# Optimization experiments

Measured on AMD Instinct MI355X. Metric: run time of the kernel, lower is better.

Reference implementation:

```python
import jax, jax.numpy as jnp
from jax import lax
import numpy as np

D_MODEL = 1024
BATCH = 8
SEQ = 2048
DEPTH = 4

GRID_W = 64
CTX_LEN = 256
N_MOD = 6
MLA_H = 4
MLA_NOPE = 64
MLA_ROPE = 32
MLA_V = 64
MLA_Q_LORA = 256
MLA_KV_LORA = 128
Q_BLOCK = 128
ROPE_THETA = 10000.0
NA_H = 4
NA_D = 64
NA_W = NA_H * NA_D
NA_ROWS = 8
NA_COLS = 16
DN_H = 4
DN_D = 128
DN_W = DN_H * DN_D
DN_CONV = 5
DN_CHUNK = 64
DN_PROJ = 4 * DN_W + 4 * DN_H
IN_W = MLA_Q_LORA + MLA_KV_LORA + MLA_ROPE + 3 * NA_W + DN_PROJ
MIX_W = MLA_H * MLA_V + NA_W + DN_W
FFN_HIDDEN = -(-8 * D_MODEL // (3 * 256)) * 256
EPS = 1e-6


def rms_norm(x, g):
    xf = x.astype(jnp.float32)
    y = xf * lax.rsqrt(jnp.mean(xf * xf, axis=-1, keepdims=True) + EPS)
    return (y * g.astype(jnp.float32)).astype(x.dtype)


def l2_norm(x):
    xf = x.astype(jnp.float32)
    return xf * lax.rsqrt(jnp.sum(xf * xf, axis=-1, keepdims=True) + EPS)


def modulate(h, shift, scale):
    return h * (1 + scale) + shift


def split_in(p):
    sizes = [MLA_Q_LORA, MLA_KV_LORA, MLA_ROPE, NA_W, NA_W, NA_W, DN_PROJ]
    offs = [int(o) for o in np.cumsum(sizes)[:-1]]
    return jnp.split(p, offs, axis=-1)


def axial_rope_tables(n_tok):
    t = jnp.arange(n_tok)
    pos = jnp.stack([t // GRID_W, t % GRID_W], axis=-1).astype(jnp.float32)
    n_freq = MLA_ROPE // 4
    inv = jnp.power(ROPE_THETA, -jnp.arange(n_freq, dtype=jnp.float32) / n_freq)
    ang = pos[:, :, None] * inv
    return jnp.cos(ang), jnp.sin(ang)


def apply_axial_rope(x, cos, sin):
    B, T, H, R = x.shape
    xa = x.astype(jnp.float32).reshape(B, T, H, 2, 2, R // 4)
    x1, x2 = xa[..., 0, :], xa[..., 1, :]
    c, s = cos[None, :, None], sin[None, :, None]
    y = jnp.stack([x1 * c - x2 * s, x1 * s + x2 * c], axis=-2)
    return y.reshape(B, T, H, R).astype(x.dtype)


def softmax_attention(q, k, v, scale):
    s = jnp.einsum('bqhd,bkhd->bhqk', q, k).astype(jnp.float32) * scale
    p = jax.nn.softmax(s, axis=-1).astype(v.dtype)
    return jnp.einsum('bhqk,bkhd->bqhd', p, v)


def blocked_attention(q, k, v, scale):
    B, T, H, d = q.shape
    nb = T // Q_BLOCK
    qb = q.reshape(B, nb, Q_BLOCK, H, d).transpose(1, 0, 2, 3, 4)
    out = lax.map(lambda blk: softmax_attention(blk, k, v, scale), qb)
    return out.transpose(1, 0, 2, 3, 4).reshape(B, T, H, v.shape[-1])


def mla_mixer(q_c, kv_c, k_pe, cq_c, ckv_c, ck_pe, g_q, g_kv, w_q_up, w_kv_up, cos, sin, need_ctx):
    B, T, _ = q_c.shape
    scale = (MLA_NOPE + MLA_ROPE) ** -0.5

    def q_heads(qc):
        return (rms_norm(qc, g_q) @ w_q_up).reshape(qc.shape[0], qc.shape[1], MLA_H, MLA_NOPE + MLA_ROPE)

    def kv_heads(kvc, pe):
        kv = (rms_norm(kvc, g_kv) @ w_kv_up).reshape(kvc.shape[0], kvc.shape[1], MLA_H, MLA_NOPE + MLA_V)
        pe = jnp.broadcast_to(pe, kv.shape[:3] + (MLA_ROPE,))
        return jnp.concatenate([kv[..., :MLA_NOPE], pe], axis=-1), kv[..., MLA_NOPE:]

    q = q_heads(q_c)
    q = jnp.concatenate([q[..., :MLA_NOPE], apply_axial_rope(q[..., MLA_NOPE:], cos, sin)], axis=-1)
    k, v = kv_heads(kv_c, apply_axial_rope(k_pe[:, :, None, :], cos, sin))
    ck, cv = kv_heads(ckv_c, ck_pe[:, :, None, :])
    keys = jnp.concatenate([ck, k], axis=1)
    vals = jnp.concatenate([cv, v], axis=1)
    out = blocked_attention(q, keys, vals, scale).reshape(B, T, MLA_H * MLA_V)
    if not need_ctx:
        return out, None
    cq = q_heads(cq_c)
    c_out = softmax_attention(cq, ck, cv, scale).reshape(cq.shape[0], cq.shape[1], MLA_H * MLA_V)
    return out, c_out


def na_mixer(q, k, v, cq, ck, cv, rel_bias, need_ctx):
    B, T, _ = q.shape
    rows = T // GRID_W
    kh = min(NA_ROWS, rows)
    heads = lambda t: t.reshape(t.shape[0], t.shape[1], NA_H, NA_D)
    q, k, v, cq, ck, cv = heads(q), heads(k), heads(v), heads(cq), heads(ck), heads(cv)
    grid = lambda t: t.reshape(B, rows, GRID_W, NA_H, NA_D)
    qg, kg, vg = grid(q), grid(k), grid(v)
    r = jnp.arange(rows)
    row_idx = jnp.clip(r - kh // 2, 0, rows - kh)[:, None] + jnp.arange(kh)[None, :]
    kb, vb = kg[:, row_idx], vg[:, row_idx]
    col = jnp.arange(GRID_W)
    col_start = jnp.clip(col - NA_COLS // 2, 0, GRID_W - NA_COLS)
    col_ok = (col[None, :] >= col_start[:, None]) & (col[None, :] < col_start[:, None] + NA_COLS)
    dr_i = row_idx - r[:, None] + NA_ROWS - 1
    dc_i = jnp.clip(col[None, :] - col[:, None] + NA_COLS - 1, 0, 2 * NA_COLS - 2)
    bias = rel_bias[:, dr_i[:, None, :, None], dc_i[None, :, None, :]].astype(jnp.float32)
    scale = NA_D ** -0.5
    s_loc = jnp.einsum('brqhd,brjkhd->bhrqjk', qg, kb).astype(jnp.float32) * scale + bias
    s_loc = jnp.where(col_ok[:, None, :], s_loc, -jnp.inf).reshape(B, NA_H, rows, GRID_W, kh * GRID_W)
    s_ctx = jnp.einsum('brqhd,bchd->bhrqc', qg, ck).astype(jnp.float32) * scale
    p = jax.nn.softmax(jnp.concatenate([s_loc, s_ctx], axis=-1), axis=-1).astype(v.dtype)
    p_loc = p[..., :kh * GRID_W].reshape(B, NA_H, rows, GRID_W, kh, GRID_W)
    p_ctx = p[..., kh * GRID_W:]
    o = (jnp.einsum('bhrqjk,brjkhd->brqhd', p_loc, vb)
         + jnp.einsum('bhrqc,bchd->brqhd', p_ctx, cv)).reshape(B, T, NA_W)
    if not need_ctx:
        return o, None
    c_out = softmax_attention(cq, ck, cv, scale).reshape(cq.shape[0], cq.shape[1], NA_W)
    return o, c_out


def centred_depthwise_conv(x, w):
    K = w.shape[0]
    return lax.conv_general_dilated(x, w[:, None, :], window_strides=(1,), padding=[(K // 2, K // 2)],
                                    dimension_numbers=('NWC', 'WIO', 'NWC'), feature_group_count=x.shape[-1])


def chunk_gated_delta_rule(q, k, v, g, beta, state, with_out):
    f32 = jnp.float32
    B, T, H, dk = q.shape
    dv = v.shape[-1]
    N = T // DN_CHUNK

    def blocks(t):
        t = t.astype(f32).reshape((B, N, DN_CHUNK, H) + t.shape[3:])
        return jnp.moveaxis(t, 3, 1)

    q = blocks(q) * dk ** -0.5
    k, v, g, beta = blocks(k), blocks(v), blocks(g), blocks(beta)
    gc = jnp.cumsum(g, axis=-1)
    idx = jnp.arange(DN_CHUNK)
    lower = idx[:, None] >= idx[None, :]
    strict = idx[:, None] > idx[None, :]
    decay = jnp.exp(jnp.where(lower, gc[..., :, None] - gc[..., None, :], -jnp.inf))
    kb = k * beta[..., None]
    L = jnp.where(strict, jnp.einsum('bhnid,bhnjd->bhnij', kb, k) * decay, 0.0)
    eye = jnp.eye(DN_CHUNK, dtype=f32)
    tinv = lax.linalg.triangular_solve(L + eye, jnp.broadcast_to(eye, L.shape), left_side=True,
                                       lower=True, unit_diagonal=True)
    u = tinv @ (v * beta[..., None])
    w = tinv @ (kb * jnp.exp(gc)[..., None])
    k_tail = k * jnp.exp(gc[..., -1:] - gc)[..., None]
    g_last = jnp.exp(gc[..., -1])
    mv = lambda t: jnp.moveaxis(t, 2, 0)
    xs = (mv(u), mv(w), mv(k_tail), mv(g_last))
    if with_out:
        q_dec = q * jnp.exp(gc)[..., None]
        a_intra = jnp.einsum('bhnid,bhnjd->bhnij', q, k) * decay
        xs = xs + (mv(q_dec), mv(a_intra))

    def step(S, xn):
        v_new = xn[0] - xn[1] @ S
        S_new = S * xn[3][..., None, None] + jnp.swapaxes(xn[2], -1, -2) @ v_new
        if with_out:
            return S_new, xn[4] @ S + xn[5] @ v_new
        return S_new, None

    S, o = lax.scan(step, state.astype(f32), xs)
    if with_out:
        o = o.transpose(1, 0, 3, 2, 4).reshape(B, T, H, dv)
    return o, S


def gated_deltanet_mixer(p, pc, conv_w, a_log, dt_bias, g_out, need_ctx):
    def prep(t):
        B, T, _ = t.shape
        qkv = jax.nn.silu(centred_depthwise_conv(t[..., :3 * DN_W], conv_w))
        q, k, v = [s.reshape(B, T, DN_H, DN_D) for s in jnp.split(qkv, 3, axis=-1)]
        a = t[..., 4 * DN_W:4 * DN_W + 2 * DN_H].reshape(B, T, 2, DN_H).astype(jnp.float32)
        b = t[..., 4 * DN_W + 2 * DN_H:].reshape(B, T, 2, DN_H).astype(jnp.float32)
        g = -jnp.exp(a_log.astype(jnp.float32)) * jax.nn.softplus(a + dt_bias.astype(jnp.float32))
        return l2_norm(q), l2_norm(k), v, g, jax.nn.sigmoid(b)

    def direction(seq, d):
        q, k, v, g, beta = seq
        f = (lambda t: jnp.flip(t, axis=1)) if d == 1 else (lambda t: t)
        return f(q), f(k), f(v), f(g[:, :, d]), f(beta[:, :, d])

    lat, cseq = prep(p), prep(pc)
    B = p.shape[0]
    o_lat, o_ctx = 0.0, 0.0
    for d in range(2):
        s0 = jnp.zeros((B, DN_H, DN_D, DN_D), jnp.float32)
        oc, s_ctx = chunk_gated_delta_rule(*direction(cseq, d), s0, need_ctx)
        ol, _ = chunk_gated_delta_rule(*direction(lat, d), s_ctx, True)
        o_lat = o_lat + (jnp.flip(ol, axis=1) if d == 1 else ol)
        if need_ctx:
            o_ctx = o_ctx + (jnp.flip(oc, axis=1) if d == 1 else oc)

    def out_gate(o, t):
        z = t[..., 3 * DN_W:4 * DN_W].reshape(o.shape).astype(jnp.float32)
        return (rms_norm(o, g_out) * jax.nn.silu(z)).reshape(o.shape[0], o.shape[1], DN_W).astype(t.dtype)

    return out_gate(o_lat, p), (out_gate(o_ctx, pc) if need_ctx else None)


def swiglu(h, w_gate, w_up, w_down):
    return (jax.nn.silu(h @ w_gate) * (h @ w_up)) @ w_down


def setup_inputs(seed: int = 0) -> dict:
    key = jax.random.key(seed)
    ks = jax.random.split(key, 24)
    nrm = lambda k, shape, s: jax.random.normal(k, shape, jnp.float32) * s
    gain = lambda k, shape: 1.0 + 0.1 * jax.random.normal(k, shape, jnp.float32)
    dt = jnp.exp(jax.random.uniform(ks[15], (DEPTH, 2, DN_H), jnp.float32, np.log(1e-3), np.log(1e-1)))
    return {
        "x": nrm(ks[0], (BATCH, SEQ, D_MODEL), 1.0),
        "c": nrm(ks[1], (BATCH, D_MODEL), 1.0),
        "ctx": nrm(ks[2], (BATCH, CTX_LEN, D_MODEL), 1.0),
        "c_ctx": nrm(ks[3], (D_MODEL,), 1.0),
        "w_ada": nrm(ks[4], (DEPTH, D_MODEL, N_MOD * D_MODEL), 0.5 * D_MODEL ** -0.5),
        "b_ada": nrm(ks[5], (DEPTH, N_MOD * D_MODEL), 0.01),
        "g_mix": gain(ks[6], (DEPTH, D_MODEL)),
        "w_in": nrm(ks[7], (DEPTH, D_MODEL, IN_W), D_MODEL ** -0.5),
# ... rest of the reference not shown
```

## Files before the change

### kernel.hip

```cpp
#include <hip/hip_runtime.h>
#include <hip/hip_bf16.h>
#include <hip/hip_cooperative_groups.h>
#include <cstdio>
namespace cg = cooperative_groups;

#define DEVI __device__ __forceinline__
typedef unsigned short bf16_t;
typedef short bf16x8 __attribute__((ext_vector_type(8)));
typedef float f32x16 __attribute__((ext_vector_type(16)));

constexpr int M_LAT = 16384, M_CTX = 2048, M_ALL = 18432;
constexpr int DM = 1024, INW = 3248, INWP = 3328, FFN = 2816;
constexpr int C_MQ = 0, C_MKV = 256, C_MPE = 384, C_NQ = 416, C_NK = 672, C_NV = 928, C_DN = 1184;
constexpr int C_DZ = C_DN + 1536, C_DA = C_DN + 2048;

constexpr size_t OFF_WIN = 0;
constexpr size_t OFF_WOUT = OFF_WIN + (size_t)INWP * 1024 * 2;
constexpr size_t OFF_WGU = OFF_WOUT + (size_t)1024 * 1024 * 2;
constexpr size_t OFF_WDN = OFF_WGU + (size_t)2 * FFN * 1024 * 2;
constexpr size_t OFF_WQUP = OFF_WDN + (size_t)1024 * FFN * 2;
constexpr size_t OFF_WKVUP = OFF_WQUP + (size_t)384 * 256 * 2;
constexpr size_t OFF_MOD = OFF_WKVUP + (size_t)512 * 128 * 2;
constexpr size_t OFF_ROPE = OFF_MOD + (size_t)4 * 9 * 6144 * 4;
constexpr size_t OFF_X = OFF_ROPE + (size_t)2048 * 16 * 2 * 4;
// ... 118 lines not shown
      b.st[1] = nx;
    }
    const unsigned old = xb_add(&bar[XB_XSUB(b.x)], 1u);
    const unsigned gen = old / nloc;
    if (old + 1u == (gen + 1u) * nloc) {
      __builtin_amdgcn_fence(__ATOMIC_RELEASE, "agent");
      asm volatile("s_waitcnt vmcnt(0)" ::: "memory");
      const unsigned og = xb_add(&bar[XB_TOP], 1u);
      const unsigned tg = og / nx;
      if (og + 1u == (tg + 1u) * nx) xb_add(&bar[XB_TOPGEN], 1u);
      else XB_SPIN(xb_ld(&bar[XB_TOPGEN]) == tg, bar);
      __builtin_amdgcn_fence(__ATOMIC_ACQUIRE, "agent");
      xb_add(&bar[XB_XGEN(b.x)], 1u);
      asm volatile("s_waitcnt vmcnt(0)" ::: "memory");
    } else {
      XB_SPIN(xb_ld(&bar[XB_XGEN(b.x)]) == gen, bar);
      __builtin_amdgcn_fence(__ATOMIC_ACQUIRE, "agent");
      asm volatile("s_waitcnt vmcnt(0)" ::: "memory");
    }
  }
  __syncthreads();
}

__device__ void phase0(const Params& p, char* smem) {
  const int tid = otid(), nb = gridDim.x, bid = blockIdx.x;
  {
    float4* X4 = (float4*)(p.ws + OFF_X);
    const float4* x4 = (const float4*)p.x;
    const float4* c4 = (const float4*)p.ctx;
    const size_t n1 = (size_t)M_LAT * 256, n2 = (size_t)M_CTX * 256;
    for (size_t i = (size_t)bid * 256 + tid; i < n1 + n2; i += (size_t)nb * 256) X4[i] = i < n1 ? x4[i] : c4[i - n1];
  }
  {
    float* rc = (float*)(p.ws + OFF_ROPE);
    float* rs = rc + 2048 * 16;
    for (int i = bid * 256 + tid; i < 2048 * 16; i += nb * 256) {
      int t = i >> 4, a = (i >> 3) & 1, j = i & 7;
      float pos = a ? (float)(t & 63) : (float)(t >> 6);
      float inv = powf(10000.f, -(float)j / 8.f);
      float ang = pos * inv;
      rc[i] = cosf(ang);
      rs[i] = sinf(ang);
    }
  }
  float* sc = (float*)smem;
  float* red = sc + 9 * 1024;
  float* MOD = (float*)(p.ws + OFF_MOD);
  bool loaded = false;
  for (int it = bid; it < 4 * 96; it += nb) {
    if (!loaded) {
      for (int i = tid; i < 9 * 1024; i += 256) {
        float v = i < 8192 ? p.c[i] : p.c_ctx[i - 8192];
        sc[i] = silu_f(v);
      }
      __syncthreads();
      loaded = true;
    }
    const int l = it / 96, n0 = (it % 96) * 64;
    const int cc = tid & 63, kg = tid >> 6;
    const float* w = p.w_ada + (size_t)l * 1024 * 6144 + n0 + cc;
    float acc[9];
#pragma unroll
    for (int b = 0; b < 9; ++b) acc[b] = 0.f;
    for (int k = kg * 256; k < kg * 256 + 256; ++k) {
      float wv = w[(size_t)k * 6144];
#pragma unroll
      for (int b = 0; b < 9; ++b) acc[b] += sc[b * 1024 + k] * wv;
    }
#pragma unroll
    for (int b = 0; b < 9; ++b) red[(kg * 9 + b) * 64 + cc] = acc[b];
    __syncthreads();
    for (int i = tid; i < 9 * 64; i += 256) {
      int b = i >> 6, c2 = i & 63;
      float s = red[(0 * 9 + b) * 64 + c2] + red[(1 * 9 + b) * 64 + c2] + red[(2 * 9 + b) * 64 + c2] +
                red[(3 * 9 + b) * 64 + c2];
      MOD[(size_t)(l * 9 + b) * 6144 + n0 + c2] = s + p.b_ada[l * 6144 + n0 + c2];
    }
    __syncthreads();
  }
}

__device__ void convT_tile(const float* __restrict__ src, int K, int N, bf16_t* __restrict__ dst, int mode,
                           const float* __restrict__ gs, int kt, int nt, float* tl) {
  const int tid = otid();
  const int k0 = kt * 64, n0 = nt * 64;
  __syncthreads();
#pragma unroll 4
  for (int i = 0; i < 16; ++i) {
    int kk = i * 4 + (tid >> 6), nn = tid & 63;
    float v = 0.f;
    if (n0 + nn < N) v = src[(size_t)(k0 + kk) * N + n0 + nn];
    if (gs) v *= gs[k0 + kk];
    tl[kk * 65 + nn] = v;
  }
  __syncthreads();
#pragma unroll 2
  for (int i = 0; i < 8; ++i) {
    int nn = i * 8 + (tid >> 5), kk = (tid & 31) * 2;
    unsigned pk = pack2(tl[kk * 65 + nn], tl[(kk + 1) * 65 + nn]);
    int n = n0 + nn;
    int drow = mode == 0 ? n : ((n >> 5) * 64 + (n & 31) + (mode == 2 ? 32 : 0));
    *(unsigned*)(dst + (size_t)drow * K + k0 + kk) = pk;
  }
}

__device__ void norm_rows(const float* __restrict__ X, bf16_t* __restrict__ H, const float* __restrict__ g,
                          const float* __restrict__ modl, int shift_i, int scale_i, int item) {
  const int w = otid() >> 6, lane = otid() & 63;
  const int row = item * 4 + w;
  const float4* xr = (const float4*)(X + (size_t)row * 1024);
  float4 v[4];
  float ss = 0.f;
#pragma unroll
  for (int i = 0; i < 4; ++i) {
    v[i] = xr[lane + 64 * i];
    ss += v[i].x * v[i].x + v[i].y * v[i].y + v[i].z * v[i].z + v[i].w * v[i].w;
  }
  ss = wave_sum(ss);
  const float r = rsqrtf(ss * (1.f / 1024.f) + 1e-6f);
  const int b = row < M_LAT ? (row >> 11) : 8;
  const float4* sh = (const float4*)(modl + b * 6144 + shift_i * 1024);
  const float4* sl = (const float4*)(modl + b * 6144 + scale_i * 1024);
  const float4* g4 = (const float4*)g;
#pragma unroll
  for (int i = 0; i < 4; ++i) {
    int c4 = lane + 64 * i;
    float4 gg = g4[c4], s4 = sh[c4], l4 = sl[c4];
    float y0 = v[i].x * r * gg.x * (1.f + l4.x) + s4.x;
    float y1 = v[i].y * r * gg.y * (1.f + l4.y) + s4.y;
    float y2 = v[i].z * r * gg.z * (1.f + l4.z) + s4.z;
    float y3 = v[i].w * r * gg.w * (1.f + l4.w) + s4.w;
    uint2 pk;
    pk.x = pack2(y0, y1);
// ... 1 lines not shown
    *(uint2*)(H + (size_t)row * 1024 + c4 * 4) = pk;
  }
}

__device__ void conv_item_late(const Params& p, int l, int i, float* tl) {
  bf16_t* Wout = (bf16_t*)(p.ws + OFF_WOUT);
  bf16_t* Wgu = (bf16_t*)(p.ws + OFF_WGU);
  bf16_t* Wdn = (bf16_t*)(p.ws + OFF_WDN);
  const float* src;
  bf16_t* dst;
  int K, N, mode = 0, ntn;
  if (i < 256) {
    src = p.w_out + (size_t)l * 1024 * 1024; K = 1024; N = 1024; dst = Wout; ntn = 16;
  } else if (i < 960) {
    i -= 256; src = p.w_gate + (size_t)l * 1024 * FFN; K = 1024; N = FFN; dst = Wgu; ntn = 44; mode = 1;
  } else if (i < 1664) {
    i -= 960; src = p.w_up + (size_t)l * 1024 * FFN; K = 1024; N = FFN; dst = Wgu; ntn = 44; mode = 2;
  } else {
    i -= 1664; src = p.w_down + (size_t)l * FFN * 1024; K = FFN; N = 1024; dst = Wdn; ntn = 16;
  }
  convT_tile(src, K, N, dst, mode, nullptr, i / ntn, i % ntn, tl);
}
constexpr int N_CONV_LATE = 256 + 3 * 704;

__device__ void phaseA(const Params& p, int l, char* smem) {
  const int nb = gridDim.x, bid = blockIdx.x;
  float* tl = (float*)smem;
  bf16_t* Win = (bf16_t*)(p.ws + OFF_WIN);
  bf16_t* Wq = (bf16_t*)(p.ws + OFF_WQUP);
  bf16_t* Wkv = (bf16_t*)(p.ws + OFF_WKVUP);
  constexpr int T0 = 16 * 52, T5 = T0 + 24, T6 = T5 + 16;
  constexpr int NORM_ITEMS = M_ALL / 4;
  for (int it = bid; it < T6 + NORM_ITEMS; it += nb) {
    if (it < T6) {
      const float* src;
      const float* gs = nullptr;
      bf16_t* dst;
      int K, N, ntn, i;
      if (it < T0) {
        i = it; src = p.w_in + (size_t)l * 1024 * INW; K = 1024; N = INW; dst = Win; ntn = 52;
      } else if (it < T5) {
        i = it - T0; src = p.w_qup + (size_t)l * 256 * 384; K = 256; N = 384; dst = Wq; ntn = 6; gs = p.g_q + l * 256;
      } else {
        i = it - T5; src = p.w_kvup + (size_t)l * 128 * 512; K = 128; N = 512; dst = Wkv; ntn = 8; gs = p.g_kv + l * 128;
      }
      convT_tile(src, K, N, dst, 0, gs, i / ntn, i % ntn, tl);
    } else {
      norm_rows((const float*)(p.ws + OFF_X), (bf16_t*)(p.ws + OFF_HM), p.g_mix + l * 1024,
                (const float*)(p.ws + OFF_MOD) + (size_t)l * 9 * 6144, 0, 1, it - T6);
    }
  }
}

DEVI void tile_map(int it, int NT, int& mt, int& nt) {
  const int xcd = it & 7, idx = it >> 3;
  const int per_group = 8 * NT;
  const int g = idx / per_group, r = idx - g * per_group;
  const int gs = min(8, 18 - 8 * g);
  mt = xcd * 18 + g * 8 + r % gs;
  nt = r / gs;
}

enum { EPI_P = 0, EPI_QUP = 1, EPI_KVUP = 2, EPI_RES = 3, EPI_GU = 4 };

template <int EPI>
__device__ void gemm_tile(const Params& p, int l, const bf16_t* __restrict__ A, int lda,
                          const bf16_t* __restrict__ BT, int K, int m0, int n0, int gate_i, char* smem) {
  constexpr int STAGE = 2 * 128 * 72;
  bf16_t* sbase = (bf16_t*)smem;
  float* rsv = (float*)(smem + 2 * STAGE * 2);
  const int tid = otid(), lane = tid & 63, w = tid >> 6, wm = w >> 1, wn = w & 1;
  const int lr = tid >> 3, lc = (tid & 7) * 8;
  __syncthreads();
  if (EPI == EPI_QUP || EPI == EPI_KVUP) {
    const int row = tid >> 1, hf = tid & 1;
    const int n8 = K / 16;
    const uint4* ap = (const uint4*)(A + (size_t)(m0 + row) * lda + hf * (K / 2));
    float ss = 0.f;
    for (int i = 0; i < n8; ++i) {
      uint4 u = ap[i];
      float a0 = bflo(u.x), a1 = bfhi(u.x), a2 = bflo(u.y), a3 = bfhi(u.y), a4 = bflo(u.z), a5 = bfhi(u.z),
            a6 = bflo(u.w), a7 = bfhi(u.w);
// ... 154 lines not shown
#pragma unroll
        for (int g = 0; g < 4; ++g) {
          const int row0 = rbase + mt * 32 + 8 * g;
          int bb, key0;
          if (row0 < M_LAT) { bb = row0 >> 11; key0 = 256 + (row0 & 2047); }
          else { bb = (row0 - M_LAT) >> 8; key0 = (row0 - M_LAT) & 255; }
          float v0 = acc[mt][nt][4 * g + 0] * rsv[row0 - m0 + 0];
          float v1 = acc[mt][nt][4 * g + 1] * rsv[row0 - m0 + 1];
          float v2 = acc[mt][nt][4 * g + 2] * rsv[row0 - m0 + 2];
          float v3 = acc[mt][nt][4 * g + 3] * rsv[row0 - m0 + 3];
          if (cc < 64) {
            bf16_t* kp = KA + ((size_t)(bb * 4 + h) * 2304 + key0) * 96 + cc;
            kp[0] = f2bf(v0); kp[96] = f2bf(v1); kp[192] = f2bf(v2); kp[288] = f2bf(v3);
          } else {
            uint2 u;
            u.x = pack2(v0, v1);
            u.y = pack2(v2, v3);
            *(uint2*)(VT + ((size_t)(bb * 4 + h) * 64 + (cc - 64)) * 2304 + key0) = u;
          }
        }
      }
  } else if (EPI == EPI_RES) {
    float* X = (float*)(p.ws + OFF_X);
    const float* modl = (const float*)(p.ws + OFF_MOD) + (size_t)l * 9 * 6144 + gate_i * 1024;
#pragma unroll
    for (int mt = 0; mt < 2; ++mt)
#pragma unroll
      for (int nt = 0; nt < 2; ++nt)
#pragma unroll
        for (int r = 0; r < 16; ++r) {
          int row = rbase + mt * 32 + (r & 3) + 8 * (r >> 2);
          int col = cbase + nt * 32 + ci;
          int b = row < M_LAT ? (row >> 11) : 8;
          float g = modl[b * 6144 + col];
          size_t idx = (size_t)row * 1024 + col;
          X[idx] = X[idx] + g * acc[mt][nt][r];
        }
  } else if (EPI == EPI_GU) {
    bf16_t* ACT = (bf16_t*)(p.ws + OFF_P);
#pragma unroll
    for (int mt = 0; mt < 2; ++mt)
#pragma unroll
      for (int r = 0; r < 16; ++r) {
        int row = rbase + mt * 32 + (r & 3) + 8 * (r >> 2);
        float gt = acc[mt][0][r], up = acc[mt][1][r];
        float a = silu_f(gt) * up;
        ACT[(size_t)row * FFN + (cbase >> 6) * 32 + ci] = f2bf(a);
      }
  }
}

template <int EPI>
__device__ void gemm_wide(const Params& p, int l, const bf16_t* __restrict__ A, int lda,
                          const bf16_t* __restrict__ BT, int K, int m0, int n0, int gate_i, char* smem) {
  bf16_t* sA = (bf16_t*)smem;
  bf16_t* sB = sA + 128 * 72;
  const int tid = otid(), lane = tid & 63, w = tid >> 6, wm = w >> 1, wn = w & 1;
  const int lr = tid >> 3, lc = (tid & 7) * 8;
  const bf16_t* Ap = A + (size_t)(m0 + lr) * lda + lc;
// ... 167 lines not shown
  {
    int vec = tid >> 2, part = tid & 3;
    int rr = vec >> 3, hv = vec & 7;
    const float* v = buf + rr * 1536 + hv * 128 + part * 32;
    float ss = 0.f;
#pragma unroll
    for (int i = 0; i < 32; ++i) ss += v[i] * v[i];
    ss += __shfl_xor(ss, 1);
    ss += __shfl_xor(ss, 2);
    if (part == 0) nrm[vec] = rsqrtf(ss + 1e-6f);
  }
  __syncthreads();
  for (int i = tid; i < 8 * 1536; i += 256) {
    int rr = i / 1536, ch = i - rr * 1536;
    float v = buf[i];
    if (ch < 1024) v *= nrm[rr * 8 + (ch >> 7)];
    DQ[(size_t)(r0 + rr) * 1536 + ch] = f2bf(v);
  }
}


DEVI int rowmap(int r, int hh) { return (r & 3) + 8 * (r >> 2) + 4 * hh; }

__device__ void dn_chunk_prep(const Params& p, int l, int item, char* smem) {
  float* tile = (float*)smem;
  float* sL0 = (float*)smem;
  float* sL1 = sL0 + 64 * 68;
  bf16_t* sKb = (bf16_t*)(smem + 34816);
  float* sg = (float*)(smem + 52224);
  float* sbt = sg + 128;
  const int tid = otid(), lane = tid & 63, w = tid >> 6, li = lane & 31, hh = lane >> 5;
  const int chunk = item >> 2, h = item & 3;
  int row0, seq_lo, seq_hi;
  if (chunk < 256) {
    int b = chunk >> 5;
    row0 = b * 2048 + (chunk & 31) * 64; seq_lo = b * 2048; seq_hi = seq_lo + 2048;
  } else {
    int cc = chunk - 256, b = cc >> 2;
    row0 = M_LAT + b * 256 + (cc & 3) * 64; seq_lo = M_LAT + b * 256; seq_hi = seq_lo + 256;
  }
  const bf16_t* P = (const bf16_t*)(p.ws + OFF_P);
  bf16_t* DQ = (bf16_t*)(p.ws + OFF_DNQKV);
  const float* AB = (const float*)(p.ws + OFF_AB);
  const float* cw = p.conv_w + (size_t)l * 5 * 1536;
  __syncthreads();
  if (w < 2) {
    const int d = w;
    const int row = d ? (row0 + 63 - lane) : (row0 + lane);
    const float Aneg = -__expf(p.a_log[l * 8 + d * 4 + h]);
    const float dtb = p.dt_bias[l * 8 + d * 4 + h];
    float a = AB[(size_t)row * 16 + d * 4 + h];
    float bb = AB[(size_t)row * 16 + 8 + d * 4 + h];
    float xx = a + dtb;
    float sp = xx > 20.f ? xx : log1pf(__expf(xx));
    float g = Aneg * sp;
#pragma unroll
    for (int o = 1; o < 64; o <<= 1) {
      float y = __shfl_up(g, o);
      if (lane >= o) g += y;
    }
    float be = 1.f / (1.f + __expf(-bb));
    sg[d * 64 + lane] = g;
    sbt[d * 64 + lane] = be;
    ((float*)(p.ws + OFF_GC))[(size_t)row * 8 + d * 4 + h] = g;
    ((float*)(p.ws + OFF_BETA))[(size_t)row * 8 + d * 4 + h] = be;
  }
  const int c = tid & 127, rh = tid >> 7;
  for (int pass = 0; pass < 3; ++pass) {
    const int off = pass == 0 ? 512 : (pass == 1 ? 0 : 1024);
    const int ch = off + h * 128 + c;
    const float w0 = cw[ch], w1 = cw[1536 + ch], w2 = cw[2 * 1536 + ch], w3 = cw[3 * 1536 + ch], w4 = cw[4 * 1536 + ch];
    float x0, x1, x2, x3, x4;
    bf16_t xr[32];
    {
      const int rb = row0 + rh * 32 - 2;
      x0 = (rb + 0 >= seq_lo) ? bf2f(P[(size_t)(rb + 0) * INWP + C_DN + ch]) : 0.f;
      x1 = (rb + 1 >= seq_lo) ? bf2f(P[(size_t)(rb + 1) * INWP + C_DN + ch]) : 0.f;
      x2 = bf2f(P[(size_t)(rb + 2) * INWP + C_DN + ch]);
      x3 = bf2f(P[(size_t)(rb + 3) * INWP + C_DN + ch]);
#pragma unroll
      for (int j = 0; j < 32; ++j) {
        const int r = rb + 4 + j;
        xr[j] = (r < seq_hi) ? P[(size_t)r * INWP + C_DN + ch] : (bf16_t)0;
      }
    }
#pragma unroll
    for (int j = 0; j < 32; ++j) {
      x4 = bf2f(xr[j]);
      float y = w0 * x0 + w1 * x1 + w2 * x2 + w3 * x3 + w4 * x4;
      y = silu_f(y);
      if (pass == 2)
        DQ[(size_t)(row0 + rh * 32 + j) * 1536 + ch] = f2bf(y);
      else
        tile[(rh * 32 + j) * 129 + c] = y;
      x0 = x1; x1 = x2; x2 = x3; x3 = x4;
    }
    if (pass < 2) {
      __syncthreads();
      const int row = tid >> 2, part = tid & 3;
      const float* tv = tile + row * 129 + part * 32;
      float ss = 0.f;
#pragma unroll
      for (int i = 0; i < 32; ++i) ss += tv[i] * tv[i];
      ss += __shfl_xor(ss, 1);
      ss += __shfl_xor(ss, 2);
      const float rn = rsqrtf(ss + 1e-6f);
      bf16_t* gp = DQ + (size_t)(row0 + row) * 1536 + off + h * 128 + part * 32;
#pragma unroll
      for (int i8 = 0; i8 < 4; ++i8) {
        uint4 u;
        u.x = pack2(tv[i8 * 8 + 0] * rn, tv[i8 * 8 + 1] * rn);
        u.y = pack2(tv[i8 * 8 + 2] * rn, tv[i8 * 8 + 3] * rn);
        u.z = pack2(tv[i8 * 8 + 4] * rn, tv[i8 * 8 + 5] * rn);
        u.w = pack2(tv[i8 * 8 + 6] * rn, tv[i8 * 8 + 7] * rn);
        *(uint4*)(gp + i8 * 8) = u;
        if (pass == 0) *(uint4*)(sKb + row * 136 + part * 32 + i8 * 8) = u;
      }
      __syncthreads();
    }
  }
  __syncthreads();
  {
    const int mi = w >> 1, ni = w & 1;
    f32x16 g;
#pragma unroll
    for (int r = 0; r < 16; ++r) g[r] = 0.f;
#pragma unroll
    for (int ks = 0; ks < 8; ++ks) {
      bf16x8 a = *(const bf16x8*)(sKb + (mi * 32 + li) * 136 + ks * 16 + hh * 8);
      bf16x8 b = *(const bf16x8*)(sKb + (ni * 32 + li) * 136 + ks * 16 + hh * 8);
      g = __builtin_amdgcn_mfma_f32_32x32x16_bf16(a, b, g, 0, 0, 0);
    }
#pragma unroll
    for (int r = 0; r < 16; ++r) {
      const int i = mi * 32 + rowmap(r, hh), m = ni * 32 + li;
      const float G = g[r];
      sL0[i * 68 + m] = (i > m) ? sbt[i] * G * __expf(sg[i] - sg[m]) : 0.f;
      const int i1 = 63 - i, m1 = 63 - m;
      sL1[i1 * 68 + m1] = (i1 > m1) ? sbt[64 + i1] * G * __expf(sg[64 + i1] - sg[64 + m1]) : 0.f;
    }
  }
  __syncthreads();
  if (w < 2) {
    const float* L = w == 0 ? sL0 : sL1;
    float t[64];
#pragma unroll
    for (int i = 0; i < 64; ++i) {
      float acc = (i == lane) ? 1.f : 0.f;
#pragma unroll
      for (int m = 0; m < i; ++m) acc -= L[i * 68 + m] * t[m];
      t[i] = acc;
    }
    bf16_t* Tg = (bf16_t*)(p.ws + OFF_OB) + (size_t)((chunk * 4 + h) * 2 + w) * 4096;
#pragma unroll
    for (int i = 0; i < 64; ++i) Tg[i * 64 + lane] = f2bf(t[i]);
  }
}

DEVI bf16x8 ld_perm(const bf16_t* p) {
  union { bf16x8 v; uint2 d[2]; } u;
  u.d[0] = *(const uint2*)(p);
  u.d[1] = *(const uint2*)(p + 8);
  return u.v;
}
DEVI bf16x8 pack8(const f32x16& x, int s) {
  union { bf16x8 v; unsigned w[4]; } u;
  u.w[0] = pack2(x[8 * s + 0], x[8 * s + 1]);
  u.w[1] = pack2(x[8 * s + 2], x[8 * s + 3]);
  u.w[2] = pack2(x[8 * s + 4], x[8 * s + 5]);
  u.w[3] = pack2(x[8 * s + 6], x[8 * s + 7]);
  return u.v;
}

__device__ void dn_scan(const Params& p, int l, int item, char* smem) {
// ... 243 lines not shown
    {
      bf16_t* obase = d ? (Pw + C_DN + h * 128) : (MIX + 512 + h * 128);
      const int ostride = d ? INWP : 1024;
#pragma unroll
      for (int e = 0; e < 4; ++e) {
        const int idx = tid + 256 * e, tok = idx >> 4, c8 = idx & 15;
        const int row = rstart + rsign * tok;
        *(uint4*)(obase + (size_t)row * ostride + c8 * 8) = *(const uint4*)(sQ + tok * 136 + c8 * 8);
      }
    }
  }
#undef SCAN_LOADS
#undef SCAN_ROW0
  __builtin_amdgcn_s_setprio(0);
}

__device__ void phaseC(const Params& p, int l, char* smem) {
  const int nb = gridDim.x, bid = blockIdx.x;
  const bf16_t* P = (const bf16_t*)(p.ws + OFF_P);
  constexpr int T0 = 144 * 3, T1 = T0 + 144 * 4, T2 = T1 + M_ALL / 8, T3 = T2 + 1152;
  for (int it = bid; it < T3; it += nb) {
    if (it < T0) {
      int i = it;
      gemm_tile<EPI_QUP>(p, l, P + C_MQ, INWP, (const bf16_t*)(p.ws + OFF_WQUP), 256, (i / 3) * 128, (i % 3) * 128, 0,
                         smem);
    } else if (it < T1) {
      int i = it - T0;
      gemm_tile<EPI_KVUP>(p, l, P + C_MKV, INWP, (const bf16_t*)(p.ws + OFF_WKVUP), 128, (i / 4) * 128, (i % 4) * 128,
                          0, smem);
    } else if (it < T2) {
      kpe_item(p, it - T1);
    } else {
      dn_chunk_prep(p, l, it - T2, smem);
    }
  }
}

__device__ void mla_flash(const Params& p, int item, char* smem) {
  bf16_t* sK = (bf16_t*)smem;
  bf16_t* sV = sK + 64 * 104;
  const int tid = otid(), lane = tid & 63, w = tid >> 6;
  const int li = lane & 31, hh = lane >> 5;
  int b, h, q0row, nkeys;
  if (item < 512) {
    b = item >> 6; h = (item >> 4) & 3; q0row = b * 2048 + (item & 15) * 128; nkeys = 2304;
  } else {
// ... 368 lines not shown
  float S[32];
#pragma unroll
  for (int i = 0; i < 32; ++i) S[i] = 0.f;
  const float Aneg = -__expf(p.a_log[l * 8 + d * 4 + h]);
  const float dtb = p.dt_bias[l * 8 + d * 4 + h];
  for (int s0 = 0; s0 < 2304; s0 += 32) {
    __syncthreads();
    for (int i = tid; i < 32 * 128; i += 256) {
      int tk = i >> 7, ch = i & 127;
      int row = dn_rowof(s0 + tk, b, d);
      qs[i] = bf2f(DQ[(size_t)row * 1536 + h * 128 + ch]);
      ks[i] = bf2f(DQ[(size_t)row * 1536 + 512 + h * 128 + ch]);
    }
    for (int i = tid; i < 32 * 64; i += 256) {
      int tk = i >> 6, ch = i & 63;
      int row = dn_rowof(s0 + tk, b, d);
      vs[i] = bf2f(DQ[(size_t)row * 1536 + 1024 + h * 128 + half * 64 + ch]);
    }
    if (tid < 32) {
      int row = dn_rowof(s0 + tid, b, d);
      float a = AB[(size_t)row * 16 + d * 4 + h];
      float bb = AB[(size_t)row * 16 + 8 + d * 4 + h];
      float xx = a + dtb;
      float sp = xx > 20.f ? xx : log1pf(__expf(xx));
      gs[tid] = __expf(Aneg * sp);
      bs[tid] = 1.f / (1.f + __expf(-bb));
    }
    __syncthreads();
    for (int tk = 0; tk < 32; ++tk) {
      const float eg = gs[tk], beta = bs[tk];
      const float vv = vs[tk * 64 + w * 16 + c];
      const float4* k4 = (const float4*)(ks + tk * 128 + kg * 32);
      const float4* q4 = (const float4*)(qs + tk * 128 + kg * 32);
      float part = 0.f;
#pragma unroll
      for (int i = 0; i < 8; ++i) {
        float4 kk = k4[i];
        S[4 * i + 0] *= eg; S[4 * i + 1] *= eg; S[4 * i + 2] *= eg; S[4 * i + 3] *= eg;
        part += kk.x * S[4 * i + 0] + kk.y * S[4 * i + 1] + kk.z * S[4 * i + 2] + kk.w * S[4 * i + 3];
      }
      part += __shfl_xor(part, 16);
      part += __shfl_xor(part, 32);
      const float delta = beta * (vv - part);
      float po = 0.f;
#pragma unroll
      for (int i = 0; i < 8; ++i) {
        float4 kk = k4[i];
// ... 2 lines not shown
        po += qq.x * S[4 * i + 0] + qq.y * S[4 * i + 1] + qq.z * S[4 * i + 2] + qq.w * S[4 * i + 3];
      }
      po += __shfl_xor(po, 16);
      po += __shfl_xor(po, 32);
      if (kg == 0) {
        int row = dn_rowof(s0 + tk, b, d);
        float o = po * 0.08838834764831845f;
        if (d == 0)
          MIX[(size_t)row * 1024 + 512 + h * 128 + col] = f2bf(o);
        else
          OB[(size_t)row * 512 + h * 128 + col] = f2bf(o);
      }
    }
  }
}

__device__ void phaseD(const Params& p, int l, char* smem) {
  const int nb = gridDim.x, bid = blockIdx.x;
  if (bid < 64) {
    dn_scan(p, l, bid, smem);
    return;
  }
  const int nb2 = nb - 64;
  for (int it = bid - 64; it < 1152 + N_CONV_LATE; it += nb2) {
    if (it < 576) {
      int item = it;
      if (it < 512) item = ((it & 7) * 64) + (it >> 3);
      mla_flash(p, item, smem);
    } else if (it < 1152) {
      na_flash(p, l, it - 576, smem);
    } else {
      conv_item_late(p, l, it - 1152, (float*)smem);
    }
  }
}

__device__ void outgate_item(const Params& p, int l, int item) {
  const int w = otid() >> 6, lane = otid() & 63;
  const int row = item * 4 + w;
  const bf16_t* P = (const bf16_t*)(p.ws + OFF_P);
  bf16_t* MIX = (bf16_t*)(p.ws + OFF_HM);
  const int h = lane >> 4, cb = (lane & 15) * 8;
  uint4 uo = *(const uint4*)(MIX + (size_t)row * 1024 + 512 + h * 128 + cb);
  uint4 ub = *(const uint4*)(P + (size_t)row * INWP + C_DN + h * 128 + cb);
  uint4 uz = *(const uint4*)(P + (size_t)row * INWP + C_DZ + h * 128 + cb);
  float o[8], z[8];
  o[0] = bflo(uo.x) + bflo(ub.x); o[1] = bfhi(uo.x) + bfhi(ub.x); o[2] = bflo(uo.y) + bflo(ub.y); o[3] = bfhi(uo.y) + bfhi(ub.y);
  o[4] = bflo(uo.z) + bflo(ub.z); o[5] = bfhi(uo.z) + bfhi(ub.z); o[6] = bflo(uo.w) + bflo(ub.w); o[7] = bfhi(uo.w) + bfhi(ub.w);
  z[0] = bflo(uz.x); z[1] = bfhi(uz.x); z[2] = bflo(uz.y); z[3] = bfhi(uz.y);
  z[4] = bflo(uz.z); z[5] = bfhi(uz.z); z[6] = bflo(uz.w); z[7] = bfhi(uz.w);
  float ss = 0.f;
#pragma unroll
  for (int e = 0; e < 8; ++e) ss += o[e] * o[e];
  ss += __shfl_xor(ss, 1);
  ss += __shfl_xor(ss, 2);
// ... 47 lines not shown
  bool again = false;
#endif
  for (int ph = p.ph_lo; ph < p.ph_hi; ++ph) {
    if (ph == 0) {
      phase0(p, smem);
    } else if (ph == N_PHASES - 1) {
      for (int it = bid; it < M_LAT / 4; it += nb) final_item(p, it);
    } else {
      const int l = (ph - 1) / 9, s = (ph - 1) % 9;
      if (s == 0) {
        phaseA(p, l, smem);
      } else if (s == 1) {
        for (int it = bid; it < 144 * 26; it += nb) {
          int mt, nt;
          tile_map(it, 26, mt, nt);
          gemm_tile<EPI_P>(p, l, (const bf16_t*)(p.ws + OFF_HM), 1024, (const bf16_t*)(p.ws + OFF_WIN), 1024,
                           mt * 128, nt * 128, 0, smem);
        }
      } else if (s == 2) {
        phaseC(p, l, smem);
      } else if (s == 3) {
        phaseD(p, l, smem);
      } else if (s == 4) {
        for (int it = bid; it < M_ALL / 4; it += nb) outgate_item(p, l, it);
      } else if (s == 5) {
        for (int it = bid; it < 144 * 8; it += nb) {
          int mt, nt;
          tile_map(it, 8, mt, nt);
          gemm_tile<EPI_RES>(p, l, (const bf16_t*)(p.ws + OFF_HM), 1024, (const bf16_t*)(p.ws + OFF_WOUT), 1024,
                             mt * 128, nt * 128, 2, smem);
        }
      } else if (s == 6) {
        for (int it = bid; it < M_ALL / 4; it += nb)
          norm_rows((const float*)(p.ws + OFF_X), (bf16_t*)(p.ws + OFF_HM), p.g_ffn + l * 1024,
                    (const float*)(p.ws + OFF_MOD) + (size_t)l * 9 * 6144, 3, 4, it);
      } else if (s == 7) {
        for (int it = bid; it < 144 * 44; it += nb) {
          int mt, nt;
          tile_map(it, 44, mt, nt);
          gemm_tile<EPI_GU>(p, l, (const bf16_t*)(p.ws + OFF_HM), 1024, (const bf16_t*)(p.ws + OFF_WGU), 1024,
                            mt * 128, nt * 128, 0, smem);
        }
      } else {
        for (int it = bid; it < 144 * 8; it += nb) {
          int mt, nt;
          tile_map(it, 8, mt, nt);
          gemm_tile<EPI_RES>(p, l, (const bf16_t*)(p.ws + OFF_P), FFN, (const bf16_t*)(p.ws + OFF_WDN), FFN,
                             mt * 128, nt * 128, 5, smem);
        }
      }
    }
#ifdef PROBE_S
    {
      const bool hit = (PROBE_S == 9) ? (ph == 0) : (ph != 0 && ph != N_PHASES - 1 && ((ph - 1) % 9) == PROBE_S);
      if (hit && !again) {
        again = true;
        if (p.use_cg) grid.sync(); else xcd_barrier(xb);
        --ph;
        continue;
      }
      again = false;
    }
#endif
    if (ph + 1 < p.ph_hi) {
      if (p.use_cg) grid.sync();
      else xcd_barrier(xb);
    }
  }
}
// ... 36 lines not shown
```

Before: 5.817 ms.

## Skip last-layer context work, overlap weight conversion, vectorize DeltaNet conv prep

Several independent changes land together. The last layer skips context-token work (MLA/NA ctx items, outgate, out-proj, FFN rows), since the context stream is not needed after that layer. The per-layer w_in/q_up/kv_up conversion moves out of phaseA: layer 0 converts in phase0 and later layers convert inside the previous layer's attention phase. The initial copy of x into the workspace is removed by reading the inputs directly in layer 0's norm and residual. DeltaNet conv prep is rewritten with vectorized bf16 loads and staged weights in LDS, and the adaLN GEMV uses an interleaved shared-memory layout. Softplus gets a series approximation for small inputs, and the triangular solve gets split accumulators, which slightly changes numerics.

```diff
diff --git a/kernel.hip b/kernel.hip
--- a/kernel.hip
+++ b/kernel.hip
@@ -164,36 +164,34 @@
   __syncthreads();
 }
 
+constexpr int N_CONV_EARLY = 16 * 52 + 24 + 16;
+__device__ void conv_item_early(const Params& p, int l, int it, float* tl);
+
 __device__ void phase0(const Params& p, char* smem) {
   const int tid = otid(), nb = gridDim.x, bid = blockIdx.x;
-  {
-    float4* X4 = (float4*)(p.ws + OFF_X);
-    const float4* x4 = (const float4*)p.x;
-    const float4* c4 = (const float4*)p.ctx;
-    const size_t n1 = (size_t)M_LAT * 256, n2 = (size_t)M_CTX * 256;
-    for (size_t i = (size_t)bid * 256 + tid; i < n1 + n2; i += (size_t)nb * 256) X4[i] = i < n1 ? x4[i] : c4[i - n1];
-  }
   {
     float* rc = (float*)(p.ws + OFF_ROPE);
     float* rs = rc + 2048 * 16;
     for (int i = bid * 256 + tid; i < 2048 * 16; i += nb * 256) {
       int t = i >> 4, a = (i >> 3) & 1, j = i & 7;
       float pos = a ? (float)(t & 63) : (float)(t >> 6);
-      float inv = powf(10000.f, -(float)j / 8.f);
+      float inv = __builtin_amdgcn_exp2f(-(float)j * (13.287712379549449f / 8.f));
       float ang = pos * inv;
       rc[i] = cosf(ang);
       rs[i] = sinf(ang);
     }
   }
+  for (int it = bid; it < N_CONV_EARLY; it += nb) conv_item_early(p, 0, it, (float*)smem);
+  __syncthreads();
   float* sc = (float*)smem;
-  float* red = sc + 9 * 1024;
+  float* red = sc + 1024 * 12;
   float* MOD = (float*)(p.ws + OFF_MOD);
   bool loaded = false;
   for (int it = bid; it < 4 * 96; it += nb) {
     if (!loaded) {
       for (int i = tid; i < 9 * 1024; i += 256) {
         float v = i < 8192 ? p.c[i] : p.c_ctx[i - 8192];
-        sc[i] = silu_f(v);
+        sc[(i & 1023) * 12 + (i >> 10)] = silu_f(v);
       }
       __syncthreads();
       loaded = true;
@@ -204,10 +202,21 @@
     float acc[9];
 #pragma unroll
     for (int b = 0; b < 9; ++b) acc[b] = 0.f;
-    for (int k = kg * 256; k < kg * 256 + 256; ++k) {
-      float wv = w[(size_t)k * 6144];
-#pragma unroll
-      for (int b = 0; b < 9; ++b) acc[b] += sc[b * 1024 + k] * wv;
+    for (int k0 = kg * 256; k0 < kg * 256 + 256; k0 += 16) {
+      float wvv[16];
+#pragma unroll
+      for (int j = 0; j < 16; ++j) wvv[j] = w[(size_t)(k0 + j) * 6144];
+#pragma unroll
+      for (int j = 0; j < 16; ++j) {
+      const int k = k0 + j;
+      const float wv = wvv[j];
+      const float4 s0 = *(const float4*)(sc + k * 12);
+      const float4 s1 = *(const float4*)(sc + k * 12 + 4);
+      const float s2 = sc[k * 12 + 8];
+      acc[0] += s0.x * wv; acc[1] += s0.y * wv; acc[2] += s0.z * wv; acc[3] += s0.w * wv;
+      acc[4] += s1.x * wv; acc[5] += s1.y * wv; acc[6] += s1.z * wv; acc[7] += s1.w * wv;
+      acc[8] += s2 * wv;
+      }
     }
 #pragma unroll
     for (int b = 0; b < 9; ++b) red[(kg * 9 + b) * 64 + cc] = acc[b];
@@ -246,11 +255,13 @@
   }
 }
 
-__device__ void norm_rows(const float* __restrict__ X, bf16_t* __restrict__ H, const float* __restrict__ g,
+__device__ void norm_rows(const Params& p, bool from_input, bf16_t* __restrict__ H, const float* __restrict__ g,
                           const float* __restrict__ modl, int shift_i, int scale_i, int item) {
   const int w = otid() >> 6, lane = otid() & 63;
   const int row = item * 4 + w;
-  const float4* xr = (const float4*)(X + (size_t)row * 1024);
+  const float* xsrc = from_input ? (row < M_LAT ? p.x + (size_t)row * 1024 : p.ctx + (size_t)(row - M_LAT) * 1024)
+                                 : (const float*)(p.ws + OFF_X) + (size_t)row * 1024;
+  const float4* xr = (const float4*)xsrc;
   float4 v[4];
   float ss = 0.f;
 #pragma unroll
@@ -298,42 +309,36 @@
   convT_tile(src, K, N, dst, mode, nullptr, i / ntn, i % ntn, tl);
 }
 constexpr int N_CONV_LATE = 256 + 3 * 704;
+__device__ void conv_item_early(const Params& p, int l, int it, float* tl) {
+  const float* src;
+  const float* gs = nullptr;
+  bf16_t* dst;
+  int K, N, ntn, i;
+  if (it < 832) {
+    i = it; src = p.w_in + (size_t)l * 1024 * INW; K = 1024; N = INW; dst = (bf16_t*)(p.ws + OFF_WIN); ntn = 52;
+  } else if (it < 856) {
+    i = it - 832; src = p.w_qup + (size_t)l * 256 * 384; K = 256; N = 384; dst = (bf16_t*)(p.ws + OFF_WQUP); ntn = 6;
+    gs = p.g_q + l * 256;
+  } else {
+    i = it - 856; src = p.w_kvup + (size_t)l * 128 * 512; K = 128; N = 512; dst = (bf16_t*)(p.ws + OFF_WKVUP); ntn = 8;
+    gs = p.g_kv + l * 128;
+  }
+  convT_tile(src, K, N, dst, 0, gs, i / ntn, i % ntn, tl);
+}
 
 __device__ void phaseA(const Params& p, int l, char* smem) {
   const int nb = gridDim.x, bid = blockIdx.x;
-  float* tl = (float*)smem;
-  bf16_t* Win = (bf16_t*)(p.ws + OFF_WIN);
-  bf16_t* Wq = (bf16_t*)(p.ws + OFF_WQUP);
-  bf16_t* Wkv = (bf16_t*)(p.ws + OFF_WKVUP);
-  constexpr int T0 = 16 * 52, T5 = T0 + 24, T6 = T5 + 16;
-  constexpr int NORM_ITEMS = M_ALL / 4;
-  for (int it = bid; it < T6 + NORM_ITEMS; it += nb) {
-    if (it < T6) {
-      const float* src;
-      const float* gs = nullptr;
-      bf16_t* dst;
-      int K, N, ntn, i;
-      if (it < T0) {
-        i = it; src = p.w_in + (size_t)l * 1024 * INW; K = 1024; N = INW; dst = Win; ntn = 52;
-      } else if (it < T5) {
-        i = it - T0; src = p.w_qup + (size_t)l * 256 * 384; K = 256; N = 384; dst = Wq; ntn = 6; gs = p.g_q + l * 256;
-      } else {
-        i = it - T5; src = p.w_kvup + (size_t)l * 128 * 512; K = 128; N = 512; dst = Wkv; ntn = 8; gs = p.g_kv + l * 128;
-      }
-      convT_tile(src, K, N, dst, 0, gs, i / ntn, i % ntn, tl);
-    } else {
-      norm_rows((const float*)(p.ws + OFF_X), (bf16_t*)(p.ws + OFF_HM), p.g_mix + l * 1024,
-                (const float*)(p.ws + OFF_MOD) + (size_t)l * 9 * 6144, 0, 1, it - T6);
-    }
-  }
-}
-
-DEVI void tile_map(int it, int NT, int& mt, int& nt) {
+  for (int it = bid; it < M_ALL / 4; it += nb)
+    norm_rows(p, l == 0, (bf16_t*)(p.ws + OFF_HM), p.g_mix + l * 1024,
+              (const float*)(p.ws + OFF_MOD) + (size_t)l * 9 * 6144, 0, 1, it);
+}
+
+DEVI void tile_map(int it, int NT, int& mt, int& nt, int MPX = 18) {
   const int xcd = it & 7, idx = it >> 3;
   const int per_group = 8 * NT;
   const int g = idx / per_group, r = idx - g * per_group;
-  const int gs = min(8, 18 - 8 * g);
-  mt = xcd * 18 + g * 8 + r % gs;
+  const int gs = min(8, MPX - 8 * g);
+  mt = xcd * MPX + g * 8 + r % gs;
   nt = r / gs;
 }
 
@@ -534,6 +539,7 @@
       }
   } else if (EPI == EPI_RES) {
     float* X = (float*)(p.ws + OFF_X);
+    const float* Xsrc = (l == 0 && gate_i == 2) ? (m0 < M_LAT ? p.x : p.ctx - (size_t)M_LAT * 1024) : X;
     const float* modl = (const float*)(p.ws + OFF_MOD) + (size_t)l * 9 * 6144 + gate_i * 1024;
 #pragma unroll
     for (int mt = 0; mt < 2; ++mt)
@@ -546,7 +552,7 @@
           int b = row < M_LAT ? (row >> 11) : 8;
           float g = modl[b * 6144 + col];
           size_t idx = (size_t)row * 1024 + col;
-          X[idx] = X[idx] + g * acc[mt][nt][r];
+          X[idx] = Xsrc[idx] + g * acc[mt][nt][r];
         }
   } else if (EPI == EPI_GU) {
     bf16_t* ACT = (bf16_t*)(p.ws + OFF_P);
@@ -760,12 +766,16 @@
 
 DEVI int rowmap(int r, int hh) { return (r & 3) + 8 * (r >> 2) + 4 * hh; }
 
+DEVI void unpack8(const uint4& u, float* f) {
+  f[0] = bflo(u.x); f[1] = bfhi(u.x); f[2] = bflo(u.y); f[3] = bfhi(u.y);
+  f[4] = bflo(u.z); f[5] = bfhi(u.z); f[6] = bflo(u.w); f[7] = bfhi(u.w);
+}
 __device__ void dn_chunk_prep(const Params& p, int l, int item, char* smem) {
-  float* tile = (float*)smem;
-  float* sL0 = (float*)smem;
+  float* sW = (float*)smem;
+  bf16_t* sKb = (bf16_t*)(smem + 7680);
+  float* sL0 = (float*)(smem + 25088);
   float* sL1 = sL0 + 64 * 68;
-  bf16_t* sKb = (bf16_t*)(smem + 34816);
-  float* sg = (float*)(smem + 52224);
+  float* sg = (float*)(smem + 59904);
   float* sbt = sg + 128;
   const int tid = otid(), lane = tid & 63, w = tid >> 6, li = lane & 31, hh = lane >> 5;
   const int chunk = item >> 2, h = item & 3;
@@ -782,6 +792,11 @@
   const float* AB = (const float*)(p.ws + OFF_AB);
   const float* cw = p.conv_w + (size_t)l * 5 * 1536;
   __syncthreads();
+  for (int i = tid; i < 5 * 384; i += 256) {
+    const int tap = i / 384, cc = i - tap * 384, type = cc >> 7, c = cc & 127;
+    const int off = type == 0 ? 512 : (type == 1 ? 0 : 1024);
+    sW[i] = cw[tap * 1536 + off + h * 128 + c];
+  }
   if (w < 2) {
     const int d = w;
     const int row = d ? (row0 + 63 - lane) : (row0 + lane);
@@ -790,7 +805,9 @@
     float a = AB[(size_t)row * 16 + d * 4 + h];
     float bb = AB[(size_t)row * 16 + 8 + d * 4 + h];
     float xx = a + dtb;
-    float sp = xx > 20.f ? xx : log1pf(__expf(xx));
+    const float ee = __expf(xx);
+    float sp = ee < 0.25f ? ee * (1.f - ee * (0.5f - ee * (0.33333333f - ee * (0.25f - 0.2f * ee))))
+                          : (xx > 20.f ? xx : __logf(1.f + ee));
     float g = Aneg * sp;
 #pragma unroll
     for (int o = 1; o < 64; o <<= 1) {
@@ -803,58 +820,56 @@
     ((float*)(p.ws + OFF_GC))[(size_t)row * 8 + d * 4 + h] = g;
     ((float*)(p.ws + OFF_BETA))[(size_t)row * 8 + d * 4 + h] = be;
   }
-  const int c = tid & 127, rh = tid >> 7;
-  for (int pass = 0; pass < 3; ++pass) {
-    const int off = pass == 0 ? 512 : (pass == 1 ? 0 : 1024);
-    const int ch = off + h * 128 + c;
-    const float w0 = cw[ch], w1 = cw[1536 + ch], w2 = cw[2 * 1536 + ch], w3 = cw[3 * 1536 + ch], w4 = cw[4 * 1536 + ch];
-    float x0, x1, x2, x3, x4;
-    bf16_t xr[32];
-    {
-      const int rb = row0 + rh * 32 - 2;
-      x0 = (rb + 0 >= seq_lo) ? bf2f(P[(size_t)(rb + 0) * INWP + C_DN + ch]) : 0.f;
-      x1 = (rb + 1 >= seq_lo) ? bf2f(P[(size_t)(rb + 1) * INWP + C_DN + ch]) : 0.f;
-      x2 = bf2f(P[(size_t)(rb + 2) * INWP + C_DN + ch]);
-      x3 = bf2f(P[(size_t)(rb + 3) * INWP + C_DN + ch]);
-#pragma unroll
-      for (int j = 0; j < 32; ++j) {
-        const int r = rb + 4 + j;
-        xr[j] = (r < seq_hi) ? P[(size_t)r * INWP + C_DN + ch] : (bf16_t)0;
-      }
-    }
-#pragma unroll
-    for (int j = 0; j < 32; ++j) {
-      x4 = bf2f(xr[j]);
-      float y = w0 * x0 + w1 * x1 + w2 * x2 + w3 * x3 + w4 * x4;
-      y = silu_f(y);
-      if (pass == 2)
-        DQ[(size_t)(row0 + rh * 32 + j) * 1536 + ch] = f2bf(y);
-      else
-        tile[(rh * 32 + j) * 129 + c] = y;
-      x0 = x1; x1 = x2; x2 = x3; x3 = x4;
-    }
-    if (pass < 2) {
-      __syncthreads();
-      const int row = tid >> 2, part = tid & 3;
-      const float* tv = tile + row * 129 + part * 32;
+  __syncthreads();
+  const int cg = tid & 15, rsub = tid >> 4;
+#pragma unroll 1
+  for (int type = 0; type < 3; ++type) {
+    const int off = type == 0 ? 512 : (type == 1 ? 0 : 1024);
+    uint4 xv[4][5];
+#pragma unroll
+    for (int e = 0; e < 4; ++e) {
+      const int row = rsub + 16 * e;
+      const bf16_t* base = P + (size_t)(row0 + row) * INWP + C_DN + off + h * 128 + cg * 8;
+#pragma unroll
+      for (int dd = 0; dd < 5; ++dd) {
+        const int r = row0 + row + dd - 2;
+        xv[e][dd] = (r >= seq_lo && r < seq_hi) ? *(const uint4*)(base + (dd - 2) * INWP) : make_uint4(0u, 0u, 0u, 0u);
+      }
+    }
+#pragma unroll
+    for (int e = 0; e < 4; ++e) {
+      const int row = rsub + 16 * e;
+      float y[8];
+#pragma unroll
+      for (int j = 0; j < 8; ++j) y[j] = 0.f;
+#pragma unroll
+      for (int dd = 0; dd < 5; ++dd) {
+        float xf[8];
+        unpack8(xv[e][dd], xf);
+        const float4 wa = *(const float4*)(sW + dd * 384 + type * 128 + cg * 8);
+        const float4 wb = *(const float4*)(sW + dd * 384 + type * 128 + cg * 8 + 4);
+        y[0] += wa.x * xf[0]; y[1] += wa.y * xf[1]; y[2] += wa.z * xf[2]; y[3] += wa.w * xf[3];
+        y[4] += wb.x * xf[4]; y[5] += wb.y * xf[5]; y[6] += wb.z * xf[6]; y[7] += wb.w * xf[7];
+      }
       float ss = 0.f;
 #pragma unroll
-      for (int i = 0; i < 32; ++i) ss += tv[i] * tv[i];
-      ss += __shfl_xor(ss, 1);
-      ss += __shfl_xor(ss, 2);
-      const float rn = rsqrtf(ss + 1e-6f);
-      bf16_t* gp = DQ + (size_t)(row0 + row) * 1536 + off + h * 128 + part * 32;
-#pragma unroll
-      for (int i8 = 0; i8 < 4; ++i8) {
-        uint4 u;
-        u.x = pack2(tv[i8 * 8 + 0] * rn, tv[i8 * 8 + 1] * rn);
-        u.y = pack2(tv[i8 * 8 + 2] * rn, tv[i8 * 8 + 3] * rn);
-        u.z = pack2(tv[i8 * 8 + 4] * rn, tv[i8 * 8 + 5] * rn);
-        u.w = pack2(tv[i8 * 8 + 6] * rn, tv[i8 * 8 + 7] * rn);
-        *(uint4*)(gp + i8 * 8) = u;
-        if (pass == 0) *(uint4*)(sKb + row * 136 + part * 32 + i8 * 8) = u;
-      }
-      __syncthreads();
+      for (int j = 0; j < 8; ++j) {
+        y[j] = silu_f(y[j]);
+        ss += y[j] * y[j];
+      }
+      if (type < 2) {
+        ss += __shfl_xor(ss, 1);
+        ss += __shfl_xor(ss, 2);
+        ss += __shfl_xor(ss, 4);
+        ss += __shfl_xor(ss, 8);
+        const float rn = rsqrtf(ss + 1e-6f);
+#pragma unroll
+        for (int j = 0; j < 8; ++j) y[j] *= rn;
+      }
+      uint4 u;
+      u.x = pack2(y[0], y[1]); u.y = pack2(y[2], y[3]); u.z = pack2(y[4], y[5]); u.w = pack2(y[6], y[7]);
+      *(uint4*)(DQ + (size_t)(row0 + row) * 1536 + off + h * 128 + cg * 8) = u;
+      if (type == 0) *(uint4*)(sKb + row * 136 + cg * 8) = u;
     }
   }
   __syncthreads();
@@ -884,10 +899,16 @@
     float t[64];
 #pragma unroll
     for (int i = 0; i < 64; ++i) {
-      float acc = (i == lane) ? 1.f : 0.f;
-#pragma unroll
-      for (int m = 0; m < i; ++m) acc -= L[i * 68 + m] * t[m];
-      t[i] = acc;
+      float a0 = (i == lane) ? 1.f : 0.f, a1 = 0.f, a2 = 0.f, a3 = 0.f;
+#pragma unroll
+      for (int m = 0; m < i; ++m) {
+        const float pr = L[i * 68 + m] * t[m];
+        if ((m & 3) == 0) a0 -= pr;
+        else if ((m & 3) == 1) a1 -= pr;
+        else if ((m & 3) == 2) a2 -= pr;
+        else a3 -= pr;
+      }
+      t[i] = (a0 + a1) + (a2 + a3);
     }
     bf16_t* Tg = (bf16_t*)(p.ws + OFF_OB) + (size_t)((chunk * 4 + h) * 2 + w) * 4096;
 #pragma unroll
@@ -1177,6 +1198,7 @@
   for (int it = bid; it < T3; it += nb) {
     if (it < T0) {
       int i = it;
+      if (l == 3 && i >= 128 * 3) continue;
       gemm_tile<EPI_QUP>(p, l, P + C_MQ, INWP, (const bf16_t*)(p.ws + OFF_WQUP), 256, (i / 3) * 128, (i % 3) * 128, 0,
                          smem);
     } else if (it < T1) {
@@ -1591,7 +1613,9 @@
       float a = AB[(size_t)row * 16 + d * 4 + h];
       float bb = AB[(size_t)row * 16 + 8 + d * 4 + h];
       float xx = a + dtb;
-      float sp = xx > 20.f ? xx : log1pf(__expf(xx));
+      const float ee = __expf(xx);
+    float sp = ee < 0.25f ? ee * (1.f - ee * (0.5f - ee * (0.33333333f - ee * (0.25f - 0.2f * ee))))
+                          : (xx > 20.f ? xx : __logf(1.f + ee));
       gs[tid] = __expf(Aneg * sp);
       bs[tid] = 1.f / (1.f + __expf(-bb));
     }
@@ -1640,15 +1664,20 @@
     return;
   }
   const int nb2 = nb - 64;
-  for (int it = bid - 64; it < 1152 + N_CONV_LATE; it += nb2) {
+  const int n_early = l < 3 ? N_CONV_EARLY : 0;
+  for (int it = bid - 64; it < 1152 + N_CONV_LATE + n_early; it += nb2) {
     if (it < 576) {
       int item = it;
       if (it < 512) item = ((it & 7) * 64) + (it >> 3);
+      else if (l == 3) continue;
       mla_flash(p, item, smem);
     } else if (it < 1152) {
+      if (l == 3 && it - 576 >= 512) continue;
       na_flash(p, l, it - 576, smem);
+    } else if (it < 1152 + N_CONV_LATE) {
+      conv_item_late(p, l, it - 1152, (float*)smem);
     } else {
-      conv_item_late(p, l, it - 1152, (float*)smem);
+      conv_item_early(p, l + 1, it - 1152 - N_CONV_LATE, (float*)smem);
     }
   }
 }
@@ -1742,29 +1771,32 @@
       } else if (s == 3) {
         phaseD(p, l, smem);
       } else if (s == 4) {
-        for (int it = bid; it < M_ALL / 4; it += nb) outgate_item(p, l, it);
+        for (int it = bid; it < (l == 3 ? M_LAT : M_ALL) / 4; it += nb) outgate_item(p, l, it);
       } else if (s == 5) {
-        for (int it = bid; it < 144 * 8; it += nb) {
+        const int mpx = l == 3 ? 16 : 18;
+        for (int it = bid; it < 8 * mpx * 8; it += nb) {
           int mt, nt;
-          tile_map(it, 8, mt, nt);
+          tile_map(it, 8, mt, nt, mpx);
           gemm_tile<EPI_RES>(p, l, (const bf16_t*)(p.ws + OFF_HM), 1024, (const bf16_t*)(p.ws + OFF_WOUT), 1024,
                              mt * 128, nt * 128, 2, smem);
         }
       } else if (s == 6) {
-        for (int it = bid; it < M_ALL / 4; it += nb)
-          norm_rows((const float*)(p.ws + OFF_X), (bf16_t*)(p.ws + OFF_HM), p.g_ffn + l * 1024,
+        for (int it = bid; it < (l == 3 ? M_LAT : M_ALL) / 4; it += nb)
+          norm_rows(p, false, (bf16_t*)(p.ws + OFF_HM), p.g_ffn + l * 1024,
                     (const float*)(p.ws + OFF_MOD) + (size_t)l * 9 * 6144, 3, 4, it);
       } else if (s == 7) {
-        for (int it = bid; it < 144 * 44; it += nb) {
+        const int mpx = l == 3 ? 16 : 18;
+        for (int it = bid; it < 8 * mpx * 44; it += nb) {
           int mt, nt;
-          tile_map(it, 44, mt, nt);
+          tile_map(it, 44, mt, nt, mpx);
           gemm_tile<EPI_GU>(p, l, (const bf16_t*)(p.ws + OFF_HM), 1024, (const bf16_t*)(p.ws + OFF_WGU), 1024,
                             mt * 128, nt * 128, 0, smem);
         }
       } else {
-        for (int it = bid; it < 144 * 8; it += nb) {
+        const int mpx = l == 3 ? 16 : 18;
+        for (int it = bid; it < 8 * mpx * 8; it += nb) {
           int mt, nt;
-          tile_map(it, 8, mt, nt);
+          tile_map(it, 8, mt, nt, mpx);
           gemm_tile<EPI_RES>(p, l, (const bf16_t*)(p.ws + OFF_P), FFN, (const bf16_t*)(p.ws + OFF_WDN), FFN,
                              mt * 128, nt * 128, 5, smem);
         }
```

After: 5.299 ms. 8.9% less time.
